# Optimization experiments

Measured on AMD Instinct MI355X. Metric: run time of the kernel, lower is better.

The kernel has to match this reference:

```python
import math, functools
import jax, jax.numpy as jnp
from jax import lax
import numpy as np


D_MODEL = 1024
BATCH = 8
SEQ = 4096
DEPTH = 2

GRID_W = 64
CTX_LEN = 256
EPS = 1e-6
ROPE_BASE = 10000.0
N_MOD = 6
F32 = jnp.float32
RET_HEADS = 4
RET_DK = 64
RET_DV = 128
RET_QK = RET_HEADS * RET_DK
RET_WIDTH = RET_HEADS * RET_DV
RET_CHUNK = 128
S5_WIDTH = D_MODEL - RET_WIDTH
S5_GROUP = 16
S5_GROUPS = S5_WIDTH // S5_GROUP
S5_STATE = 64
AB_CUTS = (RET_QK, 2 * RET_QK, 2 * RET_QK + RET_WIDTH, 2 * RET_QK + RET_WIDTH + S5_WIDTH)
AB_IN = 2 * RET_QK + 2 * RET_WIDTH + S5_WIDTH
HG_HEADS = 8
HG_DK = D_MODEL // HG_HEADS
HG_DV = D_MODEL // HG_HEADS
HG_CHUNK = 32
D_FF = 4 * D_MODEL
N_EVEN = (DEPTH + 1) // 2
N_ODD = DEPTH // 2


def _rmsnorm(x, g):
    xf = x.astype(F32)
    y = xf * lax.rsqrt(jnp.mean(jnp.square(xf), axis=-1, keepdims=True) + EPS)
    return (y * g.astype(F32)).astype(x.dtype)


def _head_rms(o):
    return o * lax.rsqrt(jnp.mean(jnp.square(o), axis=-1, keepdims=True) + EPS)


def _modulate(h, shift, scale):
    return h * (1.0 + scale) + shift


def _adaln(cond, w, b, n):
    return jnp.split(jax.nn.silu(cond) @ w + b, n, axis=-1)


def _sqrelu_mlp(h, w1, w2):
    return jnp.square(jax.nn.relu(h @ w1)) @ w2


def _flip(t, rev):
    return t[:, ::-1] if rev else t


def _split_heads(t, d):
    return t.astype(F32).reshape(t.shape[0], t.shape[1], -1, d)


def _grid_rope(n_tok):
    rows = n_tok // GRID_W
    row = jnp.broadcast_to(jnp.arange(rows, dtype=F32)[:, None], (rows, GRID_W)).reshape(-1)
    col = jnp.broadcast_to(jnp.arange(GRID_W, dtype=F32)[None, :], (rows, GRID_W)).reshape(-1)
    n_freq = RET_DK // 4
    inv = ROPE_BASE ** (-jnp.arange(n_freq, dtype=F32) / n_freq)
    ang = jnp.concatenate([row[:, None] * inv, col[:, None] * inv], axis=-1)
    return jnp.cos(ang), jnp.sin(ang)


def _rope(t, cos, sin):
    half = t.shape[-1] // 2
    t1, t2 = t[..., :half], t[..., half:]
    cs, sn = cos[None, :, None, :], sin[None, :, None, :]
    return jnp.concatenate([t1 * cs - t2 * sn, t1 * sn + t2 * cs], axis=-1)


def _retention_chunks(q, k, v, log_gamma, s0):
    b, n, h, _ = q.shape
    dv = v.shape[-1]
    c = min(RET_CHUNK, n)
    nc = n // c
    rs = lambda t: jnp.moveaxis(t.reshape(b, nc, c, h, t.shape[-1]), 1, 0)
    qc, kc, vc = rs(q), rs(k), rs(v)
    pos = jnp.arange(c, dtype=F32)
    diff = pos[:, None] - pos[None, :]
    decay = jnp.where(diff >= 0, jnp.exp(jnp.maximum(diff, 0.0)[None] * log_gamma[:, None, None]), 0.0)
    q_dec = jnp.exp((pos[:, None] + 1.0) * log_gamma[None])
    k_dec = jnp.exp((c - 1.0 - pos)[:, None] * log_gamma[None])
    c_dec = jnp.exp(c * log_gamma)
    att = jnp.einsum('nbihd,nbjhd->nbhij', qc, kc) * decay
    o_intra = jnp.einsum('nbhij,nbjhe->nbihe', att, vc)

    def step(s, inp):
        qn, kn, vn = inp
        o = jnp.einsum('bihd,ih,bhde->bihe', qn, q_dec, s)
        s = c_dec[None, :, None, None] * s + jnp.einsum('bjhd,jh,bjhe->bhde', kn, k_dec, vn)
        return s, o

    s_end, o_inter = lax.scan(step, s0, (qc, kc, vc))
    out = jnp.moveaxis(o_intra + o_inter, 0, 1).reshape(b, n, h, dv)
    return out, s_end


def _retention_state(k, v, log_gamma):
    n = k.shape[1]
    w = jnp.exp((n - 1.0 - jnp.arange(n, dtype=F32))[:, None] * log_gamma[None])
    return jnp.einsum('blhd,lh,blhe->bhde', k, w, v)


def _s5_discretise(a_re, a_im, log_dt, b_re, b_im):
    a_re, a_im = a_re.astype(F32), a_im.astype(F32)
    dt = jnp.exp(log_dt.astype(F32))[:, None]
    mag = jnp.exp(a_re * dt)
    ang = a_im * dt
    ab_re, ab_im = mag * jnp.cos(ang), mag * jnp.sin(ang)
    nr, ni = ab_re - 1.0, ab_im
    den = jnp.square(a_re) + jnp.square(a_im)
    fr = (nr * a_re + ni * a_im) / den
    fi = (ni * a_re - nr * a_im) / den
    b_re, b_im = b_re.astype(F32), b_im.astype(F32)
    bb_re = fr[..., None] * b_re - fi[..., None] * b_im
    bb_im = fr[..., None] * b_im + fi[..., None] * b_re
    return ab_re, ab_im, bb_re, bb_im


def _complex_affine_combine(e1, e2):
    a1r, a1i, b1r, b1i = e1
    a2r, a2i, b2r, b2i = e2
    return (a2r * a1r - a2i * a1i,
            a2r * a1i + a2i * a1r,
            a2r * b1r - a2i * b1i + b2r,
            a2r * b1i + a2i * b1r + b2i)


def _s5_scan(u, ab_re, ab_im, bb_re, bb_im, h0_re, h0_im):
    n = u.shape[1]
    x_re = jnp.einsum('blgm,gpm->blgp', u, bb_re)
    x_im = jnp.einsum('blgm,gpm->blgp', u, bb_im)
    x_re = x_re.at[:, 0].add(ab_re * h0_re - ab_im * h0_im)
    x_im = x_im.at[:, 0].add(ab_re * h0_im + ab_im * h0_re)
    shape = (1, n) + ab_re.shape
    a_re = jnp.broadcast_to(ab_re, shape)
    a_im = jnp.broadcast_to(ab_im, shape)
    _, _, h_re, h_im = lax.associative_scan(_complex_affine_combine, (a_re, a_im, x_re, x_im), axis=1)
    return h_re, h_im


def _s5_readout(h_re, h_im, c_re, c_im):
    return (jnp.einsum('blgp,gmp->blgm', h_re, c_re.astype(F32))
            - jnp.einsum('blgp,gmp->blgm', h_im, c_im.astype(F32)))


def _hgrn_gates(raw, lb):
    log_f = jnp.log(lb + (1.0 - lb) * jax.nn.sigmoid(raw))
    k = (1.0 - lb) * jax.nn.sigmoid(-raw)
    return log_f, k


def _hgrn_chunks(q, k, v, log_f, s0):
    b, n, h, _ = q.shape
    dv = v.shape[-1]
    c = min(HG_CHUNK, n)
    nc = n // c
    rs = lambda t: jnp.moveaxis(t.reshape(b, nc, c, h, t.shape[-1]), 1, 0)
    qc, kc, vc, lf = rs(q), rs(k), rs(v), rs(log_f)
    cum = jnp.cumsum(lf, axis=2)
    tot = cum[:, :, -1:]
    q_in = qc * jnp.exp(cum)
    k_in = kc * jnp.exp(-cum)
    k_out = kc * jnp.exp(tot - cum)
    mask = jnp.tril(jnp.ones((c, c), dtype=bool))
    att = jnp.where(mask, jnp.einsum('nbihd,nbjhd->nbhij', q_in, k_in), 0.0)
    o_intra = jnp.einsum('nbhij,nbjhe->nbihe', att, vc)

    def step(s, inp):
        qn, kn, vn, dn = inp
        o = jnp.einsum('bihd,bhde->bihe', qn, s)
        s = jnp.exp(dn)[:, 0, :, :, None] * s + jnp.einsum('bjhd,bjhe->bhde', kn, vn)
        return s, o

    s_end, o_inter = lax.scan(step, s0, (q_in, k_out, vc, tot))
    out = jnp.moveaxis(o_intra + o_inter, 0, 1).reshape(b, n, h, dv)
    return out, s_end


def _hgrn_state(k, v, log_f):
    cum = jnp.cumsum(log_f, axis=1)
    w = jnp.exp(cum[:, -1:] - cum)
    return jnp.einsum('blhd,blhe->bhde', k * w, v)


def _retention_s5_mixer(xl, xc, cos, sin, w_in, w_out, ret_logit, a_re, a_im, log_dt, b_re, b_im,
                        c_re, c_im, d_skip, w_glu, b_glu, ctx_out):
    b, n, _ = xl.shape
    bc, nc_tok, _ = xc.shape
    k_scale = RET_DK ** -0.5
    ql, kl, vl, ul, gl = jnp.split(xl @ w_in, AB_CUTS, axis=-1)
    if ctx_out:
        qc, kc, vc, uc, gc = jnp.split(xc @ w_in, AB_CUTS, axis=-1)
        qc = _split_heads(qc, RET_DK)
    else:
        kc, vc, uc = jnp.split(xc @ w_in[:, RET_QK:AB_CUTS[3]], [RET_QK, RET_QK + RET_WIDTH], axis=-1)
    ql = _rope(_split_heads(ql, RET_DK), cos, sin)
    kl = _rope(_split_heads(kl, RET_DK), cos, sin) * k_scale
    vl = _split_heads(vl, RET_DV)
    kc = _split_heads(kc, RET_DK) * k_scale
    vc = _split_heads(vc, RET_DV)
    ul_g = ul.astype(F32).reshape(b, n, S5_GROUPS, S5_GROUP)
    uc_g = uc.astype(F32).reshape(bc, nc_tok, S5_GROUPS, S5_GROUP)
    log_gamma = jax.nn.log_sigmoid(ret_logit.astype(F32))
    ret_zero = jnp.zeros((bc, RET_HEADS, RET_DK, RET_DV), F32)
    s5_zero = jnp.zeros((bc, S5_GROUPS, S5_STATE), F32)
    ret_l, ret_c, s5_l, s5_c = [], [], [], []
    for d in range(2):
        f = functools.partial(_flip, rev=(d == 1))
        lg = log_gamma[d]
        if ctx_out:
            o, s_ret = _retention_chunks(f(qc), f(kc), f(vc), lg, ret_zero)
            ret_c.append(f(o))
        else:
            s_ret = _retention_state(f(kc), f(vc), lg)
        o, _ = _retention_chunks(f(ql), f(kl), f(vl), lg, s_ret)
        ret_l.append(f(o))
        disc = _s5_discretise(a_re[d], a_im[d], log_dt[d], b_re[d], b_im[d])
        hc_re, hc_im = _s5_scan(f(uc_g), *disc, s5_zero, s5_zero)
        if ctx_out:
            s5_c.append(f(_s5_readout(hc_re, hc_im, c_re[d], c_im[d])))
        hl_re, hl_im = _s5_scan(f(ul_g), *disc, hc_re[:, -1], hc_im[:, -1])
        s5_l.append(f(_s5_readout(hl_re, hl_im, c_re[d], c_im[d])))

    def merge(ret, s5, g, u):
        bb, nn = u.shape[0], u.shape[1]
        r = _head_rms(ret[0] + ret[1]).reshape(bb, nn, RET_WIDTH) * jax.nn.silu(g.astype(F32))
        y = (s5[0] + s5[1]).reshape(bb, nn, S5_WIDTH) + d_skip.astype(F32) * u.astype(F32)
        y = jax.nn.gelu(y)
        y = y * jax.nn.sigmoid(y @ w_glu + b_glu)
        return jnp.concatenate([r, y], axis=-1) @ w_out

    yl = merge(ret_l, s5_l, gl, ul).astype(xl.dtype)
    yc = merge(ret_c, s5_c, gc, uc).astype(xc.dtype) if ctx_out else None
    return yl, yc


def _hgrn2_mixer(xl, xc, w_in, w_out, lower_bound, norm_g, ctx_out):
    D = D_MODEL
    bc = xc.shape[0]
    ql, ffl, fbl, il, gl = jnp.split(xl @ w_in, 5, axis=-1)
    if ctx_out:
        qc, ffc, fbc, ic, gc = jnp.split(xc @ w_in, 5, axis=-1)
        qc = _split_heads(qc, HG_DK)
    else:
        ffc, fbc, ic = jnp.split(xc @ w_in[:, D:4 * D], 3, axis=-1)
    ql = _split_heads(ql, HG_DK)
    il = _split_heads(il, HG_DV)
    ic = _split_heads(ic, HG_DV)
    raw_l, raw_c = (ffl, fbl), (ffc, fbc)
    zero = jnp.zeros((bc, HG_HEADS, HG_DK, HG_DV), F32)
    out_l, out_c = [], []
    for d in range(2):
        f = functools.partial(_flip, rev=(d == 1))
        lb = lower_bound[d].reshape(HG_HEADS, HG_DK)
# ... rest of the reference not shown
```

## Files before the change

kernel.hip:

```cpp
#include <hip/hip_runtime.h>
#include <cstdio>
#include <cstdint>

namespace pg8 {
#define PG8_LAS __attribute__((address_space(3)))
typedef unsigned short bf16_t;
typedef short bf16x8 __attribute__((ext_vector_type(8)));
typedef float f32x4 __attribute__((ext_vector_type(4)));
typedef unsigned u32x4 __attribute__((ext_vector_type(4)));
constexpr int BM = 256, BK = 64, HALF = 128, HTB = HALF * BK * 2, STAGE_BYTES = 8 * HTB, NXCD = 8, WGM = 8;

__host__ __device__ __forceinline__ int lds_byte(int r, int c) { const int st = (r >> 4) * 2 + (c >> 5), rr = r & 15, cc = c & 31, ob = rr * 64 + cc * 2; return st * 1024 + (ob ^ (((ob >> 9) & 1) << 5)); }
__host__ __device__ __forceinline__ void stage_rc(int b, int& R, int& C) { const int st = b / 1024, sb = b % 1024, swz = sb ^ (((sb >> 9) & 1) << 5); R = (st >> 1) * 16 + swz / 64; C = (st & 1) * 32 + (swz % 64) / 2; }
__host__ __device__ __forceinline__ int perm32(int rho) { const int n = rho >> 4, i = rho & 15; return 8 * (i >> 2) + 4 * n + (i & 3); }

struct Unit { int pm, pn; };
struct Gemm { const bf16_t* A; const bf16_t* Bt; int M, N, K, lda, ldb; };

struct StaticOrder {
    int nM, nN, nwg, G, c;
    __host__ __device__ void init(int M, int N, int G_, int c_) { nM = M / BM; nN = N / BM; nwg = nM * nN; G = G_; c = c_; }
    __host__ __device__ bool next(int i, Unit& u) const {
        const long L = (long)i * G + c; if (L >= nwg) return false;
        int wgid = (int)L; { const int q = nwg / NXCD, r = nwg % NXCD, xcd = wgid % NXCD, off = wgid / NXCD; wgid = (xcd < r ? xcd * (q + 1) : r * (q + 1) + (xcd - r) * q) + off; }
// ... 441 lines not shown
    __device__ __forceinline__ void operator()(const f32x4 (&acc)[2][2][4][2], const Unit& u, int wr, int wc, int fr, int fq) const {
        const int row0 = u.pm * BM + wr * 64 + fr, col0 = u.pn * BM + wc * 32 + 8 * fq;
#pragma unroll
        for (int ai = 0; ai < 2; ++ai)
#pragma unroll
            for (int m = 0; m < 4; ++m) { bf16* rowp = O + (size_t)(row0 + ai * HALF + m * 16) * DFF + col0;
#pragma unroll
                for (int bj = 0; bj < 2; ++bj) { f32x4 v0 = acc[ai][bj][m][0], v1 = acc[ai][bj][m][1];
                    v0 = __builtin_elementwise_max(v0, (f32x4){0.f, 0.f, 0.f, 0.f}); v1 = __builtin_elementwise_max(v1, (f32x4){0.f, 0.f, 0.f, 0.f});
                    *(v4u*)(rowp + bj * HALF) = pack2x4(v0 * v0, v1 * v1); } }
    }
};
struct EpiProj1 {
    static constexpr bool PERM = true, AFTER_DRAIN = false;
    bf16* O; const float* LB;
    __device__ __forceinline__ void operator()(const f32x4 (&acc)[2][2][4][2], const Unit& u, int wr, int wc, int fr, int fq) const {
        const int row0 = u.pm * BM + wr * 64 + fr, col0 = u.pn * BM + wc * 32 + 8 * fq;
        const int kind = u.pn >> 2;
        const bool gatek = (kind == 1) || (kind == 2);
        f32x4 lb[2][2];
#pragma unroll
        for (int bj = 0; bj < 2; ++bj)
#pragma unroll
            for (int n = 0; n < 2; ++n) lb[bj][n] = gatek ? *(const f32x4*)(LB + (size_t)(kind - 1) * 1024 + ((col0 + bj * HALF) & 1023) + 4 * n) : (f32x4){0.f, 0.f, 0.f, 0.f};
#pragma unroll
        for (int ai = 0; ai < 2; ++ai)
#pragma unroll
            for (int m = 0; m < 4; ++m) { bf16* rowp = O + (size_t)(row0 + ai * HALF + m * 16) * 5120 + col0;
#pragma unroll
                for (int bj = 0; bj < 2; ++bj) { const f32x4 v0 = acc[ai][bj][m][0], v1 = acc[ai][bj][m][1];
                    v4u w;
                    if (gatek) {
                        float l0[4], l1[4];
#pragma unroll
                        for (int i = 0; i < 4; ++i) { l0[i] = __logf(lb[bj][0][i] + (1.0f - lb[bj][0][i]) * sigmoidf_(v0[i])); l1[i] = __logf(lb[bj][1][i] + (1.0f - lb[bj][1][i]) * sigmoidf_(v1[i])); }
                        w.x = pk_f16(l0[0], l0[1]); w.y = pk_f16(l0[2], l0[3]); w.z = pk_f16(l1[0], l1[1]); w.w = pk_f16(l1[2], l1[3]);
                    } else w = pack2x4(v0, v1);
                    *(v4u*)(rowp + bj * HALF) = w; } }
    }
};

struct EpiHloc {
    static constexpr bool PERM = false, AFTER_DRAIN = false;
    float* C;
    __device__ __forceinline__ void operator()(const f32x4 (&acc)[2][2][4][2], const Unit& u, int wr, int wc, int fr, int fq) const {
        const int row0 = u.pm * BM + wr * 64 + fr, col0 = wc * 32 + 4 * fq;
#pragma unroll
        for (int ai = 0; ai < 2; ++ai)
#pragma unroll
            for (int m = 0; m < 4; ++m) { float* rowp = C + (size_t)(row0 + ai * HALF + m * 16) * 256 + col0;
#pragma unroll
                for (int bj = 0; bj < 2; ++bj)
#pragma unroll
                    for (int n = 0; n < 2; ++n) *(f32x4*)(rowp + bj * HALF + n * 16) = acc[ai][bj][m][n]; }
    }
};
struct EpiS5Out {
    static constexpr bool PERM = true, AFTER_DRAIN = false;
    const bf16* UA; const float* dskip; bf16* Y;
    __device__ __forceinline__ void operator()(const f32x4 (&acc)[2][2][4][2], const Unit& u, int wr, int wc, int fr, int fq) const {
        const int g5 = u.pm / 5, pml = u.pm - 5 * g5, pnl = u.pn - 2 * g5;
        const int r0 = pml * BM + wr * 64 + fr, col0 = pnl * BM + wc * 32 + 8 * fq;
#pragma unroll
        for (int ai = 0; ai < 2; ++ai)
#pragma unroll
            for (int m = 0; m < 4; ++m) { const int r = r0 + ai * HALF + m * 16;
                if (r < S5R) {
                    const int b = r / 136, ch = r - b * 136;
#pragma unroll
                    for (int bj = 0; bj < 2; ++bj) { const int col = col0 + bj * HALF, i5 = col >> 4, m0 = col & 15;
                        const int trow = ch < 8 ? ML + b * CTXL + ch * 32 + i5 : b * SEQL + (ch - 8) * 32 + i5;
                        const v4u uw = *(const v4u*)(UA + ((size_t)(g5 * S5RP + r) * S5K + col)); float uu[8]; unpack8(uw, uu);
                        const f32x4 d0 = *(const f32x4*)(dskip + g5 * 16 + m0), d1 = *(const f32x4*)(dskip + g5 * 16 + m0 + 4);
                        const f32x4 a0 = acc[ai][bj][m][0], a1 = acc[ai][bj][m][1];
                        const f32x4 y0 = (f32x4){gelu_tanh(a0[0] + d0[0] * uu[0]), gelu_tanh(a0[1] + d0[1] * uu[1]), gelu_tanh(a0[2] + d0[2] * uu[2]), gelu_tanh(a0[3] + d0[3] * uu[3])};
                        const f32x4 y1 = (f32x4){gelu_tanh(a1[0] + d1[0] * uu[4]), gelu_tanh(a1[1] + d1[1] * uu[5]), gelu_tanh(a1[2] + d1[2] * uu[6]), gelu_tanh(a1[3] + d1[3] * uu[7])};
                        *(v4u*)(Y + (size_t)trow * 512 + g5 * 16 + m0) = pack2x4(y0, y1); } } }
    }
};

__device__ __forceinline__ f32x2 cmul(f32x2 a, f32x2 b) { return (f32x2){a.x * b.x - a.y * b.y, a.x * b.y + a.y * b.x}; }
__device__ __forceinline__ void s5_tables_item(LAS unsigned char* lds, int g, const float* a_re, const float* a_im, const float* log_dt, const float* b_re, const float* b_im,
                                               const float* c_re, const float* c_im, bf16* Bc, bf16* Ws5) {
    const int tid = threadIdx.x;
    LAS f32x2* POW = (LAS f32x2*)lds;
    LAS f32x2* BBl = (LAS f32x2*)(lds + 33792);
    LAS f32x2* CCl = (LAS f32x2*)(lds + 50176);
    LAS float* KRN = (LAS float*)(lds + 66560);
    if (tid < 128) {
        const int d = tid >> 6, p = tid & 63, i = (d * 32 + g) * 64 + p;
        const float dt = expf(log_dt[d * 32 + g]); const float are = a_re[i], aim = a_im[i];
        const float mag = expf(are * dt), ang = aim * dt; const f32x2 ab = (f32x2){mag * cosf(ang), mag * sinf(ang)};
        const float nr = ab.x - 1.0f, ni = ab.y, den = are * are + aim * aim; const float fr = (nr * are + ni * aim) / den, fi = (ni * are - nr * aim) / den;
        f32x2 pw = (f32x2){1.f, 0.f};
        for (int e = 0; e <= 32; ++e) { POW[(d * 64 + p) * 33 + e] = pw; pw = cmul(pw, ab); }
        for (int n = 0; n < 16; ++n) { const float br = b_re[(size_t)i * 16 + n], bi = b_im[(size_t)i * 16 + n]; BBl[(d * 64 + p) * 16 + n] = (f32x2){fr * br - fi * bi, fr * bi + fi * br}; }
    }
    for (int o = tid; o < 2048; o += NWAVES * 64) { const int d = o >> 10, m = (o >> 6) & 15, p = o & 63; const size_t ci = ((size_t)(d * 32 + g) * 16 + m) * 64 + p; CCl[o] = (f32x2){c_re[ci], c_im[ci]}; }
    __syncthreads();
    for (int k = 0; k < 8; ++k) { const int o4 = tid + 512 * k, d = o4 >> 11, tau = (o4 >> 6) & 31, m = (o4 >> 2) & 15, nq = o4 & 3;
        float a0 = 0.f, a1 = 0.f, a2 = 0.f, a3 = 0.f;
        for (int p = 0; p < 64; ++p) { const f32x2 cp = cmul(CCl[(d * 16 + m) * 64 + p], POW[(d * 64 + p) * 33 + tau]); const LAS f32x2* bb = BBl + (d * 64 + p) * 16 + nq * 4;
            a0 += cp.x * bb[0].x - cp.y * bb[0].y; a1 += cp.x * bb[1].x - cp.y * bb[1].y; a2 += cp.x * bb[2].x - cp.y * bb[2].y; a3 += cp.x * bb[3].x - cp.y * bb[3].y; }
        *(LAS f32x4*)(KRN + ((d * 32 + tau) * 16 + m) * 16 + nq * 4) = (f32x4){a0, a1, a2, a3}; }
    __syncthreads();
    for (int k = 0; k < 96; ++k) { const int ch = tid + 512 * k, row = ch / 96, kc = ch - row * 96, k0 = kc * 8, i = row >> 4, m = row & 15;
        float v[8];
        if (k0 < 512) { const int j = k0 >> 4, n0 = k0 & 15;
            if (i > j) { const LAS float* s = KRN + ((0 * 32 + (i - j)) * 16 + m) * 16 + n0;
#pragma unroll
                for (int t = 0; t < 8; ++t) v[t] = s[t]; }
            else if (i < j) { const LAS float* s = KRN + ((1 * 32 + (j - i)) * 16 + m) * 16 + n0;
#pragma unroll
                for (int t = 0; t < 8; ++t) v[t] = s[t]; }
            else { const LAS float* s0 = KRN + ((0 * 32 + 0) * 16 + m) * 16 + n0; const LAS float* s1 = KRN + ((1 * 32 + 0) * 16 + m) * 16 + n0;
#pragma unroll
                for (int t = 0; t < 8; ++t) v[t] = s0[t] + s1[t]; }
        } else { const int q0 = k0 - 512, d = q0 >> 7, p0 = (q0 & 127) >> 1, e = d == 0 ? i + 1 : 32 - i;
#pragma unroll
            for (int t = 0; t < 4; ++t) { const f32x2 ca = cmul(CCl[(d * 16 + m) * 64 + p0 + t], POW[(d * 64 + p0 + t) * 33 + e]); v[2 * t] = ca.x; v[2 * t + 1] = -ca.y; } }
        *(v4u*)(Bc + ((size_t)(g * 512 + row) * S5K + k0)) = pack8(v); }
    for (int k = 0; k < 32; ++k) { const int ch = tid + 512 * k, q = ch >> 6, kc = ch & 63, k0 = kc * 8, j = k0 >> 4, n0 = k0 & 15;
        const int d = q >> 7, p = (q & 127) >> 1, ri = q & 1, ef = d == 0 ? 31 - j : j;
        const f32x2 pw = POW[(d * 64 + p) * 33 + ef]; float v[8];
#pragma unroll
        for (int t = 0; t < 8; ++t) { const f32x2 w = cmul(pw, BBl[(d * 64 + p) * 16 + n0 + t]); v[t] = ri ? w.y : w.x; }
        *(v4u*)(Ws5 + ((size_t)(g * 256 + q) * 512 + k0)) = pack8(v); }
    __syncthreads();
}
__device__ __forceinline__ void s5_scan(const float* HL, bf16* UA, const f32x2* AB, int gw, int NGW, int lane) {
    for (int w = gw; w < 512; w += NGW) {
        const int b = w >> 6, g = (w >> 1) & 31, d = w & 1;
        f32x2 a32 = AB[(d * 32 + g) * 64 + lane];
#pragma unroll
        for (int i = 0; i < 5; ++i) a32 = cmul(a32, a32);
        f32x2 h = (f32x2){0.f, 0.f};
        const size_t rbase = (size_t)g * S5RP + b * 136;
#pragma unroll 1
        for (int s0 = 0; s0 < 136; s0 += 34) {
            f32x2 hl[34];
#pragma unroll
            for (int k = 0; k < 34; ++k) { const int s = s0 + k, c = d == 0 ? s : (s < 8 ? 7 - s : 143 - s); hl[k] = *(const f32x2*)(HL + (rbase + c) * 256 + d * 128 + lane * 2); }
#pragma unroll
            for (int k = 0; k < 34; ++k) { const int s = s0 + k, c = d == 0 ? s : (s < 8 ? 7 - s : 143 - s);
                *(unsigned*)(UA + (rbase + c) * S5K + 512 + d * 128 + lane * 2) = pk2(h.x, h.y);
                h = cmul(a32, h) + hl[k]; }
        }
    }
}

typedef short bf16x8_t __attribute__((ext_vector_type(8)));
__device__ __forceinline__ bf16x8_t frag_rm(const LAS unsigned char* T, int RS, int r0, int k0, int lane) { return *(const LAS bf16x8_t*)(T + (r0 + (lane & 15)) * RS + (k0 + 8 * (lane >> 4)) * 2); }
#define MFMA16(a, b, c) __builtin_amdgcn_mfma_f32_16x16x32_bf16((a), (b), (c), 0, 0, 0)
__device__ __forceinline__ bf16x8_t scale_frag(bf16x8_t f, float sc) {
    const v4u w = __builtin_bit_cast(v4u, f); float t[8]; unpack8(w, t);
    v4u o; o.x = pk2(t[0] * sc, t[1] * sc); o.y = pk2(t[2] * sc, t[3] * sc); o.z = pk2(t[4] * sc, t[5] * sc); o.w = pk2(t[6] * sc, t[7] * sc);
    return __builtin_bit_cast(bf16x8_t, o);
}
constexpr int RCH = 34;
__device__ __forceinline__ int ret_row0(int b, int s) { return s < 2 ? ML + b * CTXL + s * 128 : b * SEQL + (s - 2) * 128; }
__device__ __forceinline__ void stage_vt(LAS unsigned char* Vt, const bf16* P0, int row0, int h, int tid) {
#pragma unroll
    for (int k = 0; k < 4; ++k) { const int c = tid + 512 * k, j = c & 127, e0 = (c >> 7) * 8;
        const v4u w = *(const v4u*)(P0 + (size_t)(row0 + j) * P0LD + 512 + h * 128 + e0);
        LAS unsigned short* p = (LAS unsigned short*)(Vt + e0 * 272 + j * 2);
        p[0 * 136] = (unsigned short)(w.x & 0xffffu); p[1 * 136] = (unsigned short)(w.x >> 16); p[2 * 136] = (unsigned short)(w.y & 0xffffu); p[3 * 136] = (unsigned short)(w.y >> 16);
        p[4 * 136] = (unsigned short)(w.z & 0xffffu); p[5 * 136] = (unsigned short)(w.z >> 16); p[6 * 136] = (unsigned short)(w.w & 0xffffu); p[7 * 136] = (unsigned short)(w.w >> 16); }
}
__device__ __forceinline__ void ret_passA_item(LAS unsigned char* lds, int it, const bf16* P0, const float* ret_logit, bf16* ULOC) {
    int tid_ = threadIdx.x; asm volatile("" : "+v"(tid_)); const int tid = tid_, lane = tid & 63, w = tid >> 6, g4 = lane >> 4;
    const int bh = it / RCH, s = it - bh * RCH, b = bh >> 2, h = bh & 3, row0 = ret_row0(b, s);
    const float lgf = log2f(1.0f / (1.0f + expf(-ret_logit[h]))), lgb = log2f(1.0f / (1.0f + expf(-ret_logit[4 + h])));
    LAS unsigned char* KtF = lds; LAS unsigned char* KtB = lds + 17408; LAS unsigned char* Vt = lds + 34816;
#pragma unroll
    for (int k = 0; k < 2; ++k) { const int c = tid + 512 * k, j = c & 127, d0 = (c >> 7) * 8;
        const v4u wv = *(const v4u*)(P0 + (size_t)(row0 + j) * P0LD + 256 + h * 64 + d0); float t[8]; unpack8(wv, t);
        const float sf = exp2f((float)(127 - j) * lgf), sb = exp2f((float)j * lgb);
        LAS unsigned short* pf = (LAS unsigned short*)(KtF + d0 * 272 + j * 2); LAS unsigned short* pb = (LAS unsigned short*)(KtB + d0 * 272 + j * 2);
#pragma unroll
        for (int i = 0; i < 8; ++i) { pf[i * 136] = (unsigned short)f2bf(t[i] * sf); pb[i * 136] = (unsigned short)f2bf(t[i] * sb); } }
    stage_vt(Vt, P0, row0, h, tid);
    __syncthreads();
    f32x4 acc[2][4];
#pragma unroll
    for (int d = 0; d < 2; ++d)
#pragma unroll
        for (int dt = 0; dt < 4; ++dt) acc[d][dt] = (f32x4){0.f, 0.f, 0.f, 0.f};
#pragma unroll
    for (int ks = 0; ks < 4; ++ks) { const bf16x8_t vb = frag_rm(Vt, 272, 16 * w, 32 * ks, lane);
#pragma unroll
        for (int dt = 0; dt < 4; ++dt) { acc[0][dt] = MFMA16(frag_rm(KtF, 272, 16 * dt, 32 * ks, lane), vb, acc[0][dt]); acc[1][dt] = MFMA16(frag_rm(KtB, 272, 16 * dt, 32 * ks, lane), vb, acc[1][dt]); } }
    const int e = 16 * w + (lane & 15);
#pragma unroll
    for (int d = 0; d < 2; ++d)
#pragma unroll
        for (int dt = 0; dt < 4; ++dt) { v2u o; o.x = pk2(acc[d][dt][0], acc[d][dt][1]); o.y = pk2(acc[d][dt][2], acc[d][dt][3]);
            *(v2u*)(ULOC + ((size_t)((bh * 2 + d) * RCH + s) * 128 + e) * 64 + 16 * dt + 4 * g4) = o; }
    __syncthreads();
}
__device__ __forceinline__ void ret_scan(const bf16* ULOC, bf16* SIN, const float* ret_logit, int gt, int NT) {
    for (int idx = gt; idx < 64 * 2048; idx += NT) {
        const int bhd = idx >> 11, off = (idx & 2047) * 4, dir = bhd & 1, h = (bhd >> 1) & 3;
        const float g128 = exp2f(128.0f * log2f(1.0f / (1.0f + expf(-ret_logit[dir * 4 + h]))));
        const size_t base = (size_t)bhd * RCH * 8192 + off;
        v2u u[RCH];
#pragma unroll
        for (int k = 0; k < RCH; ++k) { const int s = dir == 0 ? k : (k < 2 ? 1 - k : 35 - k); u[k] = *(const v2u*)(ULOC + base + (size_t)s * 8192); }
        float st[4] = {0.f, 0.f, 0.f, 0.f};
#pragma unroll
        for (int k = 0; k < RCH; ++k) { const int s = dir == 0 ? k : (k < 2 ? 1 - k : 35 - k);
            v2u o; o.x = pg8::cvt_pk_bf16(st[0], st[1]); o.y = pg8::cvt_pk_bf16(st[2], st[3]); *(v2u*)(SIN + base + (size_t)s * 8192) = o;
            st[0] = g128 * st[0] + bflo(u[k].x); st[1] = g128 * st[1] + bfhi(u[k].x); st[2] = g128 * st[2] + bflo(u[k].y); st[3] = g128 * st[3] + bfhi(u[k].y); }
    }
}
__device__ __forceinline__ void ret_passC_item(LAS unsigned char* lds, int it, const bf16* P0, const float* ret_logit, const bf16* SIN, bf16* RZ) {
    int tid_ = threadIdx.x; asm volatile("" : "+v"(tid_)); const int tid = tid_, lane = tid & 63, w = tid >> 6, g4 = lane >> 4, l15 = lane & 15;
    const int bh = it / RCH, s = it - bh * RCH, b = bh >> 2, h = bh & 3, row0 = ret_row0(b, s);
    const float lgf = log2f(1.0f / (1.0f + expf(-ret_logit[h]))), lgb = log2f(1.0f / (1.0f + expf(-ret_logit[4 + h])));
    LAS unsigned char* Qs = lds; LAS unsigned char* Ks = lds + 18432; LAS unsigned char* SfT = lds + 36864; LAS unsigned char* SbT = lds + 55296; LAS unsigned char* Vt = lds + 73728;
    LAS unsigned char* Pm = lds + 108544;
#pragma unroll
    for (int k = 0; k < 2; ++k) { const int c = tid + 512 * k, j = c >> 3, ch = c & 7;
        *(LAS v4u*)(Qs + j * 144 + ch * 16) = *(const v4u*)(P0 + (size_t)(row0 + j) * P0LD + h * 64 + ch * 8);
        *(LAS v4u*)(Ks + j * 144 + ch * 16) = *(const v4u*)(P0 + (size_t)(row0 + j) * P0LD + 256 + h * 64 + ch * 8);
        *(LAS v4u*)(SfT + j * 144 + ch * 16) = *(const v4u*)(SIN + ((size_t)((bh * 2 + 0) * RCH + s) * 128 + j) * 64 + ch * 8);
        *(LAS v4u*)(SbT + j * 144 + ch * 16) = *(const v4u*)(SIN + ((size_t)((bh * 2 + 1) * RCH + s) * 128 + j) * 64 + ch * 8); }
    stage_vt(Vt, P0, row0, h, tid);
    __syncthreads();
    f32x4 accO[8], accA[8];
#pragma unroll
    for (int t = 0; t < 8; ++t) { accO[t] = (f32x4){0.f, 0.f, 0.f, 0.f}; accA[t] = (f32x4){0.f, 0.f, 0.f, 0.f}; }
    { const int il = 16 * w + l15;
      const float af = exp2f((float)(il + 1) * lgf), ab = exp2f((float)(128 - il) * lgb);
#pragma unroll
      for (int ks = 0; ks < 2; ++ks) { const bf16x8_t q = frag_rm(Qs, 144, 16 * w, 32 * ks, lane); const bf16x8_t qf = scale_frag(q, af), qb = scale_frag(q, ab);
#pragma unroll
          for (int t = 0; t < 8; ++t) { accA[t] = MFMA16(q, frag_rm(Ks, 144, 16 * t, 32 * ks, lane), accA[t]);
              accO[t] = MFMA16(qf, frag_rm(SfT, 144, 16 * t, 32 * ks, lane), accO[t]); accO[t] = MFMA16(qb, frag_rm(SbT, 144, 16 * t, 32 * ks, lane), accO[t]); } } }
    __syncthreads();
#pragma unroll
    for (int t = 0; t < 8; ++t)
#pragma unroll
        for (int r = 0; r < 4; ++r) { const int i = 16 * w + 4 * g4 + r, j = 16 * t + l15;
            const float dm = i > j ? exp2f((float)(i - j) * lgf) : (i < j ? exp2f((float)(j - i) * lgb) : 2.0f);
            *(LAS unsigned short*)(Pm + i * 272 + j * 2) = (unsigned short)f2bf(accA[t][r] * dm); }
    __syncthreads();
#pragma unroll
    for (int ks = 0; ks < 4; ++ks) { const bf16x8_t p = frag_rm(Pm, 272, 16 * w, 32 * ks, lane);
#pragma unroll
        for (int t = 0; t < 8; ++t) accO[t] = MFMA16(p, frag_rm(Vt, 272, 16 * t, 32 * ks, lane), accO[t]); }
#pragma unroll
    for (int r = 0; r < 4; ++r) { float ss = 0.f;
#pragma unroll
        for (int t = 0; t < 8; ++t) ss += accO[t][r] * accO[t][r];
        const float rs = 1.0f / sqrtf(sum16(ss) * (1.f / 128.f) + EPSN);
        const size_t row = (size_t)(row0 + 16 * w + 4 * g4 + r);
#pragma unroll
        for (int t = 0; t < 8; ++t) { const int e = 16 * t + l15; const float gt = bf2f(P0[row * P0LD + 1024 + h * 128 + e]);
            RZ[row * 1024 + h * 128 + e] = (bf16)f2bf(accO[t][r] * rs * siluf_(gt)); } }
    __syncthreads();
}
__device__ __forceinline__ int hg_row0(int b, int dir, int st) {
    if (st < 8) { const int c = dir ? 7 - st : st; return ML + b * CTXL + c * 32; }
    const int c = dir ? 135 - st : st - 8; return b * SEQL + c * 32;
}
struct HgRaw { v4u q0, q1, l0, l1, v; };
#define HG_ISSUE(R_, st_) do { const int r0_ = hg_row0(b, dir, (st_)); \
        const bf16* qp_ = P1 + (size_t)(r0_ + rtok) * 5120 + h * 128 + rseg; \
        (R_).q0 = *(const v4u*)qp_; (R_).q1 = *(const v4u*)(qp_ + (size_t)16 * 5120); (R_).l0 = *(const v4u*)(qp_ + 1024 + dir * 1024); (R_).l1 = *(const v4u*)(qp_ + (size_t)16 * 5120 + 1024 + dir * 1024); \
        (R_).v = *(const v4u*)(P1 + (size_t)(r0_ + tv) * 5120 + 3072 + h * 128 + eh * 64 + eseg); } while (0)
__device__ __forceinline__ float f16bits(unsigned short hbits) { return (float)__builtin_bit_cast(_Float16, hbits); }
__device__ __forceinline__ void hgrn_item(LAS unsigned char* lds, int it, const bf16* P1, bf16* OS, unsigned char* ws) {
    int tid_ = threadIdx.x; asm volatile("" : "+v"(tid_)); const int tid = tid_;
    const int lane = tid & 63, w = tid >> 6, g4 = lane >> 4, l15 = lane & 15;
    const bool active = w < 4;
    const int dir = it & 1, et = w & 3, td = tid & 255, d = td & 127, tq = td >> 7, tv = td >> 3, eseg = (td & 7) * 8;
    const int rtok = td >> 4, rseg = (td & 15) * 8;
    const int b = it >> 5, h = (it >> 2) & 7, eh = (it >> 1) & 1;
    LAS unsigned char* base = lds;
    LAS unsigned char* QI = base; LAS unsigned char* KI = base + 8704; LAS unsigned char* LR = base + 17408; LAS unsigned char* KT = base + 26112; LAS unsigned char* VT = base + 36352; LAS unsigned char* PM = base + 41472;
    LAS float* DEC = (LAS float*)(base + 44032);
    f32x4 S[8];
#pragma unroll
    for (int t = 0; t < 8; ++t) S[t] = (f32x4){0.f, 0.f, 0.f, 0.f};
    HgRaw R[4];
    v2u pend[2] = {(v2u){0u, 0u}, (v2u){0u, 0u}};
    if (active) { HG_ISSUE(R[0], 0); HG_ISSUE(R[1], 1); HG_ISSUE(R[2], 2); }
#pragma unroll 1
    for (int st4 = 0; st4 < 136; st4 += 4) {
#pragma unroll
    for (int u = 0; u < 4; ++u) {
        const int st = st4 + u;
        const int row0 = hg_row0(b, dir, st);
        __syncthreads();
        if (active) {
        *(LAS v4u*)(QI + rtok * 272 + rseg * 2) = R[u].q0; *(LAS v4u*)(QI + (rtok + 16) * 272 + rseg * 2) = R[u].q1;
        *(LAS v4u*)(LR + rtok * 272 + rseg * 2) = R[u].l0; *(LAS v4u*)(LR + (rtok + 16) * 272 + rseg * 2) = R[u].l1;
        const v4u vr = R[u].v;
        { LAS unsigned short* vp = (LAS unsigned short*)(VT + eseg * 80 + tv * 2);
          vp[0 * 40] = (unsigned short)(vr.x & 0xffffu); vp[1 * 40] = (unsigned short)(vr.x >> 16); vp[2 * 40] = (unsigned short)(vr.y & 0xffffu); vp[3 * 40] = (unsigned short)(vr.y >> 16);
          vp[4 * 40] = (unsigned short)(vr.z & 0xffffu); vp[5 * 40] = (unsigned short)(vr.z >> 16); vp[6 * 40] = (unsigned short)(vr.w & 0xffffu); vp[7 * 40] = (unsigned short)(vr.w >> 16); }
        if (st >= 9) { const int prow = hg_row0(b, dir, st - 1);
            bf16* obase = dir == 0 ? OS + (size_t)prow * 1024 : (bf16*)(ws + ws_ob(b)) + (size_t)(prow - b * SEQL) * 1024;
#pragma unroll
            for (int t2 = 0; t2 < 2; ++t2) *(v2u*)(obase + (size_t)(16 * t2 + l15) * 1024 + h * 128 + eh * 64 + 16 * et + 4 * g4) = pend[t2]; }
        if (st + 3 < 136) HG_ISSUE(R[(u + 3) & 3], st + 3);
        }
        __syncthreads();
        if (active) {
            const int dpl = lane & 15, tq8 = lane >> 4, d0 = 2 * ((w & 3) * 16 + dpl), t0 = tq8 * 8;
            float la[8], lb[8], Ta = 0.f, Tb = 0.f;
#pragma unroll
            for (int i = 0; i < 8; ++i) { const unsigned wv = *(const LAS unsigned*)(LR + (t0 + i) * 272 + d0 * 2); la[i] = f16lo(wv); lb[i] = f16hi(wv); Ta += la[i]; Tb += lb[i]; }
            const float A0 = __shfl(Ta, dpl), A1 = __shfl(Ta, 16 + dpl), A2 = __shfl(Ta, 32 + dpl), A3 = __shfl(Ta, 48 + dpl);
            const float B0 = __shfl(Tb, dpl), B1 = __shfl(Tb, 16 + dpl), B2 = __shfl(Tb, 32 + dpl), B3 = __shfl(Tb, 48 + dpl);
            const float tota = (A0 + A1) + (A2 + A3), totb = (B0 + B1) + (B2 + B3);
            float basea, baseb;
            if (dir == 0) { basea = (tq8 > 0 ? A0 : 0.f) + (tq8 > 1 ? A1 : 0.f) + (tq8 > 2 ? A2 : 0.f); baseb = (tq8 > 0 ? B0 : 0.f) + (tq8 > 1 ? B1 : 0.f) + (tq8 > 2 ? B2 : 0.f); }
            else          { basea = (tq8 < 3 ? A3 : 0.f) + (tq8 < 2 ? A2 : 0.f) + (tq8 < 1 ? A1 : 0.f); baseb = (tq8 < 3 ? B3 : 0.f) + (tq8 < 2 ? B2 : 0.f) + (tq8 < 1 ? B1 : 0.f); }
            float ea = __expf(basea), eb = __expf(baseb); const float eta = __expf(tota), etb = __expf(totb);
            float koa[8], kob[8];
#pragma unroll
            for (int ii = 0; ii < 8; ++ii) { const int i = dir == 0 ? ii : 7 - ii;
                const float fa = __expf(la[i]), fb = __expf(lb[i]); ea *= fa; eb *= fb;
                LAS unsigned* qp = (LAS unsigned*)(QI + (t0 + i) * 272 + d0 * 2); const unsigned qw = *qp;
                const float kia = (1.0f - fa) * __builtin_amdgcn_rcpf(ea), kib = (1.0f - fb) * __builtin_amdgcn_rcpf(eb);
                *qp = pk2(bflo(qw) * ea, bfhi(qw) * eb);
                *(LAS unsigned*)(KI + (t0 + i) * 272 + d0 * 2) = pk2(kia, kib);
                koa[i] = kia * eta; kob[i] = kib * etb; }
            v4u k0, k1;
            k0.x = pk2(koa[0], koa[1]); k0.y = pk2(koa[2], koa[3]); k0.z = pk2(koa[4], koa[5]); k0.w = pk2(koa[6], koa[7]);
            k1.x = pk2(kob[0], kob[1]); k1.y = pk2(kob[2], kob[3]); k1.z = pk2(kob[4], kob[5]); k1.w = pk2(kob[6], kob[7]);
            *(LAS v4u*)(KT + d0 * 80 + t0 * 2) = k0; *(LAS v4u*)(KT + (d0 + 1) * 80 + t0 * 2) = k1;
            if (tq8 == 0) { DEC[d0] = eta; DEC[d0 + 1] = etb; }
        }
        __syncthreads();
        if (active) {
            const int it1 = et >> 1, jt1 = et & 1;
            f32x4 ap = (f32x4){0.f, 0.f, 0.f, 0.f};
#pragma unroll
            for (int ks = 0; ks < 4; ++ks) ap = MFMA16(frag_rm(QI, 272, 16 * it1, 32 * ks, lane), frag_rm(KI, 272, 16 * jt1, 32 * ks, lane), ap);
#pragma unroll
            for (int r = 0; r < 4; ++r) { const int i = 16 * it1 + 4 * g4 + r, j = 16 * jt1 + l15; const bool keep = dir == 0 ? (j <= i) : (j >= i);
                *(LAS unsigned short*)(PM + i * 80 + j * 2) = keep ? (unsigned short)f2bf(ap[r]) : (unsigned short)0; }
        }
        __syncthreads();
        if (active) {
            bf16x8_t sb[4];
#pragma unroll
            for (int ks = 0; ks < 4; ++ks) { v4u t; t.x = pk2(S[2 * ks][0], S[2 * ks][1]); t.y = pk2(S[2 * ks][2], S[2 * ks][3]); t.z = pk2(S[2 * ks + 1][0], S[2 * ks + 1][1]); t.w = pk2(S[2 * ks + 1][2], S[2 * ks + 1][3]);
                sb[ks] = __builtin_bit_cast(bf16x8_t, t); }
            const bf16x8_t vfrag = frag_rm(VT, 80, 16 * et, 0, lane);
            f32x4 o[2];
#pragma unroll
            for (int t2 = 0; t2 < 2; ++t2) {
                o[t2] = MFMA16(vfrag, frag_rm(PM, 80, 16 * t2, 0, lane), ((f32x4){0.f, 0.f, 0.f, 0.f}));
#pragma unroll
                for (int ks = 0; ks < 4; ++ks) { const LAS unsigned char* qrow = QI + (16 * t2 + l15) * 272 + (32 * ks + 4 * g4) * 2;
                    const v2u qa = *(const LAS v2u*)qrow, qb = *(const LAS v2u*)(qrow + 32);
                    v4u qq; qq.x = qa.x; qq.y = qa.y; qq.z = qb.x; qq.w = qb.y;
                    o[t2] = MFMA16(sb[ks], __builtin_bit_cast(bf16x8_t, qq), o[t2]); }
            }
#pragma unroll
            for (int dt = 0; dt < 8; ++dt) { const f32x4 dv = *(const LAS f32x4*)(DEC + 16 * dt + 4 * g4);
                S[dt] = MFMA16(frag_rm(KT, 80, 16 * dt, 0, lane), vfrag, S[dt] * dv); }
#pragma unroll
            for (int t2 = 0; t2 < 2; ++t2) { pend[t2].x = pk2(o[t2][0], o[t2][1]); pend[t2].y = pk2(o[t2][2], o[t2][3]); }
        }
    }
    }
    if (active) { const int prow = hg_row0(b, dir, 135);
      bf16* obase = dir == 0 ? OS + (size_t)prow * 1024 : (bf16*)(ws + ws_ob(b)) + (size_t)(prow - b * SEQL) * 1024;
#pragma unroll
      for (int t2 = 0; t2 < 2; ++t2) *(v2u*)(obase + (size_t)(16 * t2 + l15) * 1024 + h * 128 + eh * 64 + 16 * et + 4 * g4) = pend[t2]; }
    __syncthreads();
}

struct Args { const float* in[28]; float* out; unsigned char* ws; };
enum { I_X = 0, I_C, I_CTX, I_CCTX, I_WMOD, I_BMOD, I_NMIX, I_NMLP, I_W1, I_W2, I_ABWIN, I_ABWOUT, I_RETL, I_S5ARE, I_S5AIM, I_S5DT, I_S5BRE, I_S5BIM, I_S5CRE, I_S5CIM, I_S5D, I_S5WGLU, I_S5BGLU, I_HGWIN, I_HGWOUT, I_HGLB, I_HGNORM, I_NFIN };

__global__ void __launch_bounds__(NWAVES * 64, 2) mk_fwd(Args args) {
    extern __shared__ __attribute__((aligned(16))) unsigned char lds_raw[];
    LAS unsigned char* lds = (LAS unsigned char*)lds_raw;
    volatile LAS unsigned* MISC = (volatile LAS unsigned*)(lds + MISC_OFF);
    const int tid = threadIdx.x, lane = tid & 63, wave = __builtin_amdgcn_readfirstlane(tid >> 6);
    const int G = gridDim.x;
    const int vcu = (G % 8 == 0) ? ((int)blockIdx.x % 8) * (G / 8) + (int)blockIdx.x / 8 : (int)blockIdx.x;
    const int gw = vcu * NWAVES + wave, NGW = G * NWAVES;
    unsigned char* ws = args.ws;
    gu32* ctl = (gu32*)(ws + WS_CTL);
    for (int u = tid; u < (LDS_BYTES - LDSCTL_OFF) / 4; u += NWAVES * 64) ((LAS unsigned*)(lds + LDSCTL_OFF))[u] = 0u;
    __syncthreads();
    XcdBarrier bar = xcd_barrier_post((unsigned*)(ctl + CW_BAR), MISC + 8);
#define GRID_BAR() xcd_barrier(bar)

    float* MOD = (float*)(ws + WS_MOD); float* CS = (float*)(ws + WS_CS);
    f32x2* AB = (f32x2*)(ws + WS_S5T); float* LB = (float*)(ws + WS_LB);
    float* HC = (float*)(ws + WS_HC);
    bf16* Win0 = (bf16*)(ws + WS_WIN0); bf16* Wout0 = (bf16*)(ws + WS_WOUT0); bf16* Wglu = (bf16*)(ws + WS_WGLU);
    bf16* W1t0 = (bf16*)(ws + WS_W1_0); bf16* W2t0 = (bf16*)(ws + WS_W2_0); bf16* W1t1 = (bf16*)(ws + WS_W1_1); bf16* W2t1 = (bf16*)(ws + WS_W2_1); bf16* Whg = (bf16*)(ws + WS_WHG); bf16* Whgo = (bf16*)(ws + WS_WHGO);
    bf16* XN = (bf16*)(ws + WS_XN); bf16* P0b = (bf16*)(ws + WS_P0); bf16* P1b = (bf16*)(ws + WS_P1); bf16* Hb = (bf16*)(ws + WS_H);
    bf16* ULOC = (bf16*)(ws + WS_ULOC); bf16* SIN = (bf16*)(ws + WS_SIN);
    bf16* UA = (bf16*)(ws + WS_UA); bf16* Bc = (bf16*)(ws + WS_BC); bf16* Ws5 = (bf16*)(ws + WS_WS5); float* HLOC = (float*)(ws + WS_HLOC);
    bf16* RZ = (bf16*)(ws + WS_RZ); bf16* Yb = (bf16*)(ws + WS_Y); bf16* OS = (bf16*)(ws + WS_XN);
    float* OUT = args.out;

    {
        LAS float* scr = (LAS float*)(lds + RING_OFF + wave * 16384);
        constexpr int I_A = 16 * 64, I_B = 16 * 32, I_G = 8 * 16, I_1 = 16 * 128, I_2 = 64 * 32, I_H = 16 * 160, I_O = 16 * 32;
        constexpr int NITEMS = I_A + I_B + I_G + 2 * I_1 + 2 * I_2 + I_H + I_O;
        for (int it = gw; it < NITEMS; it += NGW) {
            int r = it;
// ... 123 lines not shown
```

Measured before the change: 2.954 ms.

## Use LDS transpose reads for retention K/V operands and swap MFMA operand order

Stages K and V for retention pass A and pass C in row-major LDS layout with vector stores, replacing scalar transposed 16-bit scatter writes. The transposed operand fragments are produced with ds_read_tr16_b64 instructions. Pass C swaps MFMA operand order so each lane holds a row's outputs, which lets the decay-masked P matrix and the gated output be written as packed vectors. The silu gate values are prefetched before the barrier, and the row-norm reduction uses two shuffles instead of sum16. This relies on the gfx950 transpose-read builtin and on matching fragment index mapping, so a mapping mistake would give wrong results.

```diff
diff --git a/kernel.hip b/kernel.hip
--- a/kernel.hip
+++ b/kernel.hip
@@ -617,6 +617,14 @@
 typedef short bf16x8_t __attribute__((ext_vector_type(8)));
 __device__ __forceinline__ bf16x8_t frag_rm(const LAS unsigned char* T, int RS, int r0, int k0, int lane) { return *(const LAS bf16x8_t*)(T + (r0 + (lane & 15)) * RS + (k0 + 8 * (lane >> 4)) * 2); }
 #define MFMA16(a, b, c) __builtin_amdgcn_mfma_f32_16x16x32_bf16((a), (b), (c), 0, 0, 0)
+typedef short v4i16_t __attribute__((ext_vector_type(4)));
+__device__ __forceinline__ bf16x8_t frag_tr(const LAS unsigned char* T, int RS, int k0, int n0, int lane) {
+    const int g = lane >> 4, q = (lane & 15) >> 2, p = lane & 3;
+    const LAS unsigned char* a = T + (k0 + 8 * g + q) * RS + (n0 + 4 * p) * 2;
+    const v4i16_t lo = __builtin_amdgcn_ds_read_tr16_b64_v4i16((LAS v4i16_t*)a);
+    const v4i16_t hi = __builtin_amdgcn_ds_read_tr16_b64_v4i16((LAS v4i16_t*)(a + 4 * RS));
+    return (bf16x8_t){lo[0], lo[1], lo[2], lo[3], hi[0], hi[1], hi[2], hi[3]};
+}
 __device__ __forceinline__ bf16x8_t scale_frag(bf16x8_t f, float sc) {
     const v4u w = __builtin_bit_cast(v4u, f); float t[8]; unpack8(w, t);
     v4u o; o.x = pk2(t[0] * sc, t[1] * sc); o.y = pk2(t[2] * sc, t[3] * sc); o.z = pk2(t[4] * sc, t[5] * sc); o.w = pk2(t[6] * sc, t[7] * sc);
@@ -624,27 +632,24 @@
 }
 constexpr int RCH = 34;
 __device__ __forceinline__ int ret_row0(int b, int s) { return s < 2 ? ML + b * CTXL + s * 128 : b * SEQL + (s - 2) * 128; }
-__device__ __forceinline__ void stage_vt(LAS unsigned char* Vt, const bf16* P0, int row0, int h, int tid) {
-#pragma unroll
-    for (int k = 0; k < 4; ++k) { const int c = tid + 512 * k, j = c & 127, e0 = (c >> 7) * 8;
-        const v4u w = *(const v4u*)(P0 + (size_t)(row0 + j) * P0LD + 512 + h * 128 + e0);
-        LAS unsigned short* p = (LAS unsigned short*)(Vt + e0 * 272 + j * 2);
-        p[0 * 136] = (unsigned short)(w.x & 0xffffu); p[1 * 136] = (unsigned short)(w.x >> 16); p[2 * 136] = (unsigned short)(w.y & 0xffffu); p[3 * 136] = (unsigned short)(w.y >> 16);
-        p[4 * 136] = (unsigned short)(w.z & 0xffffu); p[5 * 136] = (unsigned short)(w.z >> 16); p[6 * 136] = (unsigned short)(w.w & 0xffffu); p[7 * 136] = (unsigned short)(w.w >> 16); }
+__device__ __forceinline__ void stage_v(LAS unsigned char* Vs, const bf16* P0, int row0, int h, int tid) {
+#pragma unroll
+    for (int k = 0; k < 4; ++k) { const int c = tid + 512 * k, j = c >> 4, ch = c & 15;
+        *(LAS v4u*)(Vs + j * 272 + ch * 16) = *(const v4u*)(P0 + (size_t)(row0 + j) * P0LD + 512 + h * 128 + ch * 8); }
 }
 __device__ __forceinline__ void ret_passA_item(LAS unsigned char* lds, int it, const bf16* P0, const float* ret_logit, bf16* ULOC) {
     int tid_ = threadIdx.x; asm volatile("" : "+v"(tid_)); const int tid = tid_, lane = tid & 63, w = tid >> 6, g4 = lane >> 4;
     const int bh = it / RCH, s = it - bh * RCH, b = bh >> 2, h = bh & 3, row0 = ret_row0(b, s);
     const float lgf = log2f(1.0f / (1.0f + expf(-ret_logit[h]))), lgb = log2f(1.0f / (1.0f + expf(-ret_logit[4 + h])));
-    LAS unsigned char* KtF = lds; LAS unsigned char* KtB = lds + 17408; LAS unsigned char* Vt = lds + 34816;
-#pragma unroll
-    for (int k = 0; k < 2; ++k) { const int c = tid + 512 * k, j = c & 127, d0 = (c >> 7) * 8;
-        const v4u wv = *(const v4u*)(P0 + (size_t)(row0 + j) * P0LD + 256 + h * 64 + d0); float t[8]; unpack8(wv, t);
+    LAS unsigned char* Kf = lds; LAS unsigned char* Kb = lds + 18432; LAS unsigned char* Vs = lds + 36864;
+#pragma unroll
+    for (int k = 0; k < 2; ++k) { const int c = tid + 512 * k, j = c >> 3, ch = c & 7;
+        const v4u wv = *(const v4u*)(P0 + (size_t)(row0 + j) * P0LD + 256 + h * 64 + ch * 8); float t[8]; unpack8(wv, t);
         const float sf = exp2f((float)(127 - j) * lgf), sb = exp2f((float)j * lgb);
-        LAS unsigned short* pf = (LAS unsigned short*)(KtF + d0 * 272 + j * 2); LAS unsigned short* pb = (LAS unsigned short*)(KtB + d0 * 272 + j * 2);
-#pragma unroll
-        for (int i = 0; i < 8; ++i) { pf[i * 136] = (unsigned short)f2bf(t[i] * sf); pb[i * 136] = (unsigned short)f2bf(t[i] * sb); } }
-    stage_vt(Vt, P0, row0, h, tid);
+        v4u of, ob; of.x = pk2(t[0] * sf, t[1] * sf); of.y = pk2(t[2] * sf, t[3] * sf); of.z = pk2(t[4] * sf, t[5] * sf); of.w = pk2(t[6] * sf, t[7] * sf);
+        ob.x = pk2(t[0] * sb, t[1] * sb); ob.y = pk2(t[2] * sb, t[3] * sb); ob.z = pk2(t[4] * sb, t[5] * sb); ob.w = pk2(t[6] * sb, t[7] * sb);
+        *(LAS v4u*)(Kf + j * 144 + ch * 16) = of; *(LAS v4u*)(Kb + j * 144 + ch * 16) = ob; }
+    stage_v(Vs, P0, row0, h, tid);
     __syncthreads();
     f32x4 acc[2][4];
 #pragma unroll
@@ -652,9 +657,9 @@
 #pragma unroll
         for (int dt = 0; dt < 4; ++dt) acc[d][dt] = (f32x4){0.f, 0.f, 0.f, 0.f};
 #pragma unroll
-    for (int ks = 0; ks < 4; ++ks) { const bf16x8_t vb = frag_rm(Vt, 272, 16 * w, 32 * ks, lane);
-#pragma unroll
-        for (int dt = 0; dt < 4; ++dt) { acc[0][dt] = MFMA16(frag_rm(KtF, 272, 16 * dt, 32 * ks, lane), vb, acc[0][dt]); acc[1][dt] = MFMA16(frag_rm(KtB, 272, 16 * dt, 32 * ks, lane), vb, acc[1][dt]); } }
+    for (int ks = 0; ks < 4; ++ks) { const bf16x8_t vb = frag_tr(Vs, 272, 32 * ks, 16 * w, lane);
+#pragma unroll
+        for (int dt = 0; dt < 4; ++dt) { acc[0][dt] = MFMA16(frag_tr(Kf, 144, 32 * ks, 16 * dt, lane), vb, acc[0][dt]); acc[1][dt] = MFMA16(frag_tr(Kb, 144, 32 * ks, 16 * dt, lane), vb, acc[1][dt]); } }
     const int e = 16 * w + (lane & 15);
 #pragma unroll
     for (int d = 0; d < 2; ++d)
@@ -682,7 +687,7 @@
     int tid_ = threadIdx.x; asm volatile("" : "+v"(tid_)); const int tid = tid_, lane = tid & 63, w = tid >> 6, g4 = lane >> 4, l15 = lane & 15;
     const int bh = it / RCH, s = it - bh * RCH, b = bh >> 2, h = bh & 3, row0 = ret_row0(b, s);
     const float lgf = log2f(1.0f / (1.0f + expf(-ret_logit[h]))), lgb = log2f(1.0f / (1.0f + expf(-ret_logit[4 + h])));
-    LAS unsigned char* Qs = lds; LAS unsigned char* Ks = lds + 18432; LAS unsigned char* SfT = lds + 36864; LAS unsigned char* SbT = lds + 55296; LAS unsigned char* Vt = lds + 73728;
+    LAS unsigned char* Qs = lds; LAS unsigned char* Ks = lds + 18432; LAS unsigned char* SfT = lds + 36864; LAS unsigned char* SbT = lds + 55296; LAS unsigned char* Vs = lds + 73728;
     LAS unsigned char* Pm = lds + 108544;
 #pragma unroll
     for (int k = 0; k < 2; ++k) { const int c = tid + 512 * k, j = c >> 3, ch = c & 7;
@@ -690,39 +695,42 @@
         *(LAS v4u*)(Ks + j * 144 + ch * 16) = *(const v4u*)(P0 + (size_t)(row0 + j) * P0LD + 256 + h * 64 + ch * 8);
         *(LAS v4u*)(SfT + j * 144 + ch * 16) = *(const v4u*)(SIN + ((size_t)((bh * 2 + 0) * RCH + s) * 128 + j) * 64 + ch * 8);
         *(LAS v4u*)(SbT + j * 144 + ch * 16) = *(const v4u*)(SIN + ((size_t)((bh * 2 + 1) * RCH + s) * 128 + j) * 64 + ch * 8); }
-    stage_vt(Vt, P0, row0, h, tid);
+    stage_v(Vs, P0, row0, h, tid);
+    const int il = 16 * w + l15;
+    const size_t row = (size_t)(row0 + il);
+    v2u gatew[8];
+#pragma unroll
+    for (int t = 0; t < 8; ++t) gatew[t] = *(const v2u*)(P0 + row * P0LD + 1024 + h * 128 + 16 * t + 4 * g4);
     __syncthreads();
     f32x4 accO[8], accA[8];
 #pragma unroll
     for (int t = 0; t < 8; ++t) { accO[t] = (f32x4){0.f, 0.f, 0.f, 0.f}; accA[t] = (f32x4){0.f, 0.f, 0.f, 0.f}; }
-    { const int il = 16 * w + l15;
-      const float af = exp2f((float)(il + 1) * lgf), ab = exp2f((float)(128 - il) * lgb);
+    { const float af = exp2f((float)(il + 1) * lgf), ab = exp2f((float)(128 - il) * lgb);
 #pragma unroll
       for (int ks = 0; ks < 2; ++ks) { const bf16x8_t q = frag_rm(Qs, 144, 16 * w, 32 * ks, lane); const bf16x8_t qf = scale_frag(q, af), qb = scale_frag(q, ab);
 #pragma unroll
-          for (int t = 0; t < 8; ++t) { accA[t] = MFMA16(q, frag_rm(Ks, 144, 16 * t, 32 * ks, lane), accA[t]);
-              accO[t] = MFMA16(qf, frag_rm(SfT, 144, 16 * t, 32 * ks, lane), accO[t]); accO[t] = MFMA16(qb, frag_rm(SbT, 144, 16 * t, 32 * ks, lane), accO[t]); } } }
-    __syncthreads();
-#pragma unroll
-    for (int t = 0; t < 8; ++t)
-#pragma unroll
-        for (int r = 0; r < 4; ++r) { const int i = 16 * w + 4 * g4 + r, j = 16 * t + l15;
-            const float dm = i > j ? exp2f((float)(i - j) * lgf) : (i < j ? exp2f((float)(j - i) * lgb) : 2.0f);
-            *(LAS unsigned short*)(Pm + i * 272 + j * 2) = (unsigned short)f2bf(accA[t][r] * dm); }
+          for (int t = 0; t < 8; ++t) { accA[t] = MFMA16(frag_rm(Ks, 144, 16 * t, 32 * ks, lane), q, accA[t]);
+              accO[t] = MFMA16(frag_rm(SfT, 144, 16 * t, 32 * ks, lane), qf, accO[t]); accO[t] = MFMA16(frag_rm(SbT, 144, 16 * t, 32 * ks, lane), qb, accO[t]); } } }
+#pragma unroll
+    for (int t = 0; t < 8; ++t) { float pv[4];
+#pragma unroll
+        for (int r = 0; r < 4; ++r) { const int j = 16 * t + 4 * g4 + r;
+            const float dm = il > j ? exp2f((float)(il - j) * lgf) : (il < j ? exp2f((float)(j - il) * lgb) : 2.0f); pv[r] = accA[t][r] * dm; }
+        v2u pw; pw.x = pk2(pv[0], pv[1]); pw.y = pk2(pv[2], pv[3]); *(LAS v2u*)(Pm + il * 272 + (16 * t + 4 * g4) * 2) = pw; }
     __syncthreads();
 #pragma unroll
     for (int ks = 0; ks < 4; ++ks) { const bf16x8_t p = frag_rm(Pm, 272, 16 * w, 32 * ks, lane);
 #pragma unroll
-        for (int t = 0; t < 8; ++t) accO[t] = MFMA16(p, frag_rm(Vt, 272, 16 * t, 32 * ks, lane), accO[t]); }
-#pragma unroll
-    for (int r = 0; r < 4; ++r) { float ss = 0.f;
-#pragma unroll
-        for (int t = 0; t < 8; ++t) ss += accO[t][r] * accO[t][r];
-        const float rs = 1.0f / sqrtf(sum16(ss) * (1.f / 128.f) + EPSN);
-        const size_t row = (size_t)(row0 + 16 * w + 4 * g4 + r);
-#pragma unroll
-        for (int t = 0; t < 8; ++t) { const int e = 16 * t + l15; const float gt = bf2f(P0[row * P0LD + 1024 + h * 128 + e]);
-            RZ[row * 1024 + h * 128 + e] = (bf16)f2bf(accO[t][r] * rs * siluf_(gt)); } }
+        for (int t = 0; t < 8; ++t) accO[t] = MFMA16(frag_tr(Vs, 272, 32 * ks, 16 * t, lane), p, accO[t]); }
+    float ss = 0.f;
+#pragma unroll
+    for (int t = 0; t < 8; ++t) ss += (accO[t][0] * accO[t][0] + accO[t][1] * accO[t][1]) + (accO[t][2] * accO[t][2] + accO[t][3] * accO[t][3]);
+    ss += __shfl_xor(ss, 16); ss += __shfl_xor(ss, 32);
+    const float rs = 1.0f / sqrtf(ss * (1.f / 128.f) + EPSN);
+#pragma unroll
+    for (int t = 0; t < 8; ++t) { const float g0 = bflo(gatew[t].x), g1 = bfhi(gatew[t].x), g2 = bflo(gatew[t].y), g3 = bfhi(gatew[t].y);
+        v2u o; o.x = pk2(accO[t][0] * rs * siluf_(g0), accO[t][1] * rs * siluf_(g1)); o.y = pk2(accO[t][2] * rs * siluf_(g2), accO[t][3] * rs * siluf_(g3));
+        *(v2u*)(RZ + row * 1024 + h * 128 + 16 * t + 4 * g4) = o; }
     __syncthreads();
 }
 __device__ __forceinline__ int hg_row0(int b, int dir, int st) {
```

Result: no change. 2.922 ms (-1.1%).
